# Kernel tuning notes

Measured on AMD Instinct MI355X. Metric: run time of the kernel, lower is better.

The kernel has to match this reference:

```python
"""Hybrid decoder block over all SEQ positions at once.

16 learned meta tokens (Hymba style) are prepended to the sequence. Each layer is one
pre-norm mixer sub-layer. A single combined input projection feeds two parallel causal
branches, each widened Mamba-style with a SiLU gate path:
  A) a multi-scale causal pooling mixer (PoolFormer style): trailing means over 2/4/8/16
     positions per channel group, minus the token, per-group linear map, per-channel scale;
  B) a chunked gated DeltaNet (Qwen3-Next style): short causal conv on q/k/v, L2-normalised
     q/k, per-head decay and beta, gated RMSNorm on the output.
Each branch is projected to D_MODEL, the branches are merged with per-channel sigmoid gates
(Griffin style), then one output projection and a residual add. A final RMSNorm follows and
the meta-token positions are dropped.

Inputs: x (BATCH, SEQ, D_MODEL) float32 plus learned parameters (stacked over DEPTH).
Output: (BATCH, SEQ, D_MODEL).
"""
import jax
import jax.numpy as jnp
from jax import lax
import numpy as np

D_MODEL = 2048
BATCH = 4
SEQ = 2048
DEPTH = 1

N_META = 16
POOL_GROUPS = 4
POOL_WINDOWS = (2, 4, 8, 16)
POOL_WIDTH = D_MODEL // 2
POOL_GROUP_DIM = POOL_WIDTH // POOL_GROUPS
DN_HEADS = 16
DN_HEAD_DIM = 128
DN_WIDTH = DN_HEADS * DN_HEAD_DIM
CONV_WIDTH = 4
CHUNK = 64
NORM_EPS = 1e-6
IN_SPLIT_SIZES = (POOL_WIDTH, POOL_WIDTH, DN_WIDTH, DN_WIDTH, DN_WIDTH, DN_WIDTH, DN_HEADS, DN_HEADS, D_MODEL, D_MODEL)
IN_COLS = 2 * POOL_WIDTH + 4 * DN_WIDTH + 2 * DN_HEADS + 2 * D_MODEL


def rmsnorm(x, w):
    xf = x.astype(jnp.float32)
    y = xf * lax.rsqrt(jnp.mean(xf * xf, axis=-1, keepdims=True) + NORM_EPS)
    return (y * w.astype(jnp.float32)).astype(x.dtype)


def l2norm(x):
    return x * lax.rsqrt(jnp.sum(x * x, axis=-1, keepdims=True) + NORM_EPS)


def causal_multiscale_pool(u, mix_w, scale):
    Bsz, L, _ = u.shape
    uf = u.astype(jnp.float32)
    csum = jnp.concatenate([jnp.zeros((Bsz, 1, POOL_WIDTH), jnp.float32), jnp.cumsum(uf, axis=1)], axis=1)
    t = jnp.arange(1, L + 1)
    pooled = []
    for gi, w in enumerate(POOL_WINDOWS):
        c = csum[..., gi * POOL_GROUP_DIM:(gi + 1) * POOL_GROUP_DIM]
        lag = jnp.pad(c, ((0, 0), (w, 0), (0, 0)))[:, :L + 1]
        cnt = jnp.minimum(t, w).astype(jnp.float32)[None, :, None]
        pooled.append((c[:, 1:] - lag[:, 1:]) / cnt)
    pooled = jnp.concatenate(pooled, axis=-1) - uf
    pooled = pooled.reshape(Bsz, L, POOL_GROUPS, POOL_GROUP_DIM)
    mixed = jnp.einsum('blgc,gcd->blgd', pooled, mix_w.astype(jnp.float32)).reshape(Bsz, L, POOL_WIDTH)
    return mixed * scale.astype(jnp.float32)


def causal_depthwise_conv_silu(x, w):
    K = w.shape[0]
    L = x.shape[1]
    xp = jnp.pad(x, ((0, 0), (K - 1, 0), (0, 0)))
    y = xp[:, K - 1:K - 1 + L] * w[K - 1]
    for kk in range(K - 1):
        y = y + xp[:, kk:kk + L] * w[kk]
    return jax.nn.silu(y)


def chunk_gated_delta_rule(q, k, v, beta, g):
    Bsz, Lp, H, Dk = q.shape
    Dv = v.shape[-1]
    N = Lp // CHUNK

    def to_chunks(t):
        return jnp.moveaxis(t.reshape((Bsz, N, CHUNK) + t.shape[2:]), 3, 1)

    q, k, v, beta, g = to_chunks(q), to_chunks(k), to_chunks(v), to_chunks(beta), to_chunks(g)
    gcum = jnp.cumsum(g, axis=-1)
    causal = jnp.tril(jnp.ones((CHUNK, CHUNK), bool))
    strict = jnp.tril(jnp.ones((CHUNK, CHUNK), bool), -1)
    diff = gcum[..., :, None] - gcum[..., None, :]
    decay = jnp.where(causal, jnp.exp(jnp.where(causal, diff, 0.0)), 0.0)
    k_beta = k * beta[..., None]
    v_beta = v * beta[..., None]
    lmat = jnp.where(strict, jnp.einsum('bhncd,bhnsd->bhncs', k_beta, k) * decay, 0.0)
    eye = jnp.eye(CHUNK, dtype=jnp.float32)
    tmat = lax.linalg.triangular_solve(eye + lmat, jnp.broadcast_to(eye, lmat.shape), left_side=True, lower=True)
    u_c = jnp.einsum('bhncs,bhnsd->bhncd', tmat, v_beta)
    w_c = jnp.einsum('bhncs,bhnsd->bhncd', tmat, k_beta * jnp.exp(gcum)[..., None])
    qk = jnp.where(causal, jnp.einsum('bhncd,bhnsd->bhncs', q, k) * decay, 0.0)
    q_dec = q * jnp.exp(gcum)[..., None]
    k_dec = k * jnp.exp(gcum[..., -1:] - gcum)[..., None]
    g_last = jnp.exp(gcum[..., -1])

    def step(S, xs):
        u_i, w_i, q_i, k_i, qk_i, gl_i = xs
        v_new = u_i - jnp.einsum('bhcd,bhde->bhce', w_i, S)
        o_i = jnp.einsum('bhcd,bhde->bhce', q_i, S) + jnp.einsum('bhcs,bhse->bhce', qk_i, v_new)
        S = S * gl_i[..., None, None] + jnp.einsum('bhcd,bhce->bhde', k_i, v_new)
        return S, o_i

    xs = tuple(jnp.moveaxis(t, 2, 0) for t in (u_c, w_c, q_dec, k_dec, qk, g_last))
    S0 = jnp.zeros((Bsz, H, Dk, Dv), jnp.float32)
    _, o = lax.scan(step, S0, xs)
    o = jnp.transpose(o, (1, 0, 3, 2, 4))
    return o.reshape(Bsz, Lp, H, Dv)


def gated_deltanet_branch(q, k, v, z, b, a, conv_w, A_log, dt_bias, norm_w):
    Bsz, L, _ = q.shape
    qkv = causal_depthwise_conv_silu(jnp.concatenate([q, k, v], axis=-1), conv_w)
    q, k, v = jnp.split(qkv.astype(jnp.float32), 3, axis=-1)
    heads = lambda t: t.reshape(Bsz, L, DN_HEADS, DN_HEAD_DIM)
    q = l2norm(heads(q)) * (DN_HEAD_DIM ** -0.5)
    k = l2norm(heads(k))
    v = heads(v)
    beta = jax.nn.sigmoid(b.astype(jnp.float32))
    g = -jnp.exp(A_log.astype(jnp.float32)) * jax.nn.softplus(a.astype(jnp.float32) + dt_bias.astype(jnp.float32))
    pad = (-N_META) % CHUNK
    front = lambda t: jnp.pad(t, ((0, 0), (pad, 0)) + ((0, 0),) * (t.ndim - 2))
    o = chunk_gated_delta_rule(front(q), front(k), front(v), front(beta), front(g))[:, pad:]
    o = rmsnorm(o, norm_w) * jax.nn.silu(heads(z.astype(jnp.float32)))
    return o.reshape(Bsz, L, DN_WIDTH)


def hybrid_layer(h, norm_w, w_in, conv_w, A_log, dt_bias, pool_mix, pool_scale, dn_norm_w, w_pool_out, w_dn_out, w_o):
    xn = rmsnorm(h, norm_w)
    proj = xn @ w_in
    splits = np.cumsum(IN_SPLIT_SIZES[:-1]).tolist()
    u_pool, z_pool, q, k, v, z_dn, b, a, gate_pool, gate_dn = jnp.split(proj, splits, axis=-1)
    y_pool = (causal_multiscale_pool(u_pool, pool_mix, pool_scale) * jax.nn.silu(z_pool.astype(jnp.float32))).astype(h.dtype)
    y_dn = gated_deltanet_branch(q, k, v, z_dn, b, a, conv_w, A_log, dt_bias, dn_norm_w).astype(h.dtype)
    merged = jax.nn.sigmoid(gate_pool) * (y_pool @ w_pool_out) + jax.nn.sigmoid(gate_dn) * (y_dn @ w_dn_out)
    return h + merged @ w_o


def setup_inputs(seed: int = 0) -> dict:
    key = jax.random.key(seed)
    ks = jax.random.split(key, 14)
    nrm = jax.random.normal
    x = nrm(ks[0], (BATCH, SEQ, D_MODEL), jnp.float32)
    meta_tokens = nrm(ks[1], (N_META, D_MODEL), jnp.float32)
    norm_w = 1.0 + 0.02 * nrm(ks[2], (DEPTH, D_MODEL), jnp.float32)
    w_in = nrm(ks[3], (DEPTH, D_MODEL, IN_COLS), jnp.float32) * D_MODEL ** -0.5
    conv_w = nrm(ks[4], (DEPTH, CONV_WIDTH, 3 * DN_WIDTH), jnp.float32) * CONV_WIDTH ** -0.5
    A_log = jnp.log(jax.random.uniform(ks[5], (DEPTH, DN_HEADS), jnp.float32, minval=1.0, maxval=16.0))
    dt = jnp.exp(jax.random.uniform(ks[6], (DEPTH, DN_HEADS), jnp.float32, minval=float(np.log(1e-3)), maxval=float(np.log(1e-1))))
    dt_bias = dt + jnp.log(-jnp.expm1(-dt))
    pool_mix = nrm(ks[7], (DEPTH, POOL_GROUPS, POOL_GROUP_DIM, POOL_GROUP_DIM), jnp.float32) * POOL_GROUP_DIM ** -0.5
    pool_scale = 1.0 + 0.02 * nrm(ks[8], (DEPTH, POOL_WIDTH), jnp.float32)
    dn_norm_w = 1.0 + 0.02 * nrm(ks[9], (DEPTH, DN_HEAD_DIM), jnp.float32)
    w_pool_out = nrm(ks[10], (DEPTH, POOL_WIDTH, D_MODEL), jnp.float32) * POOL_WIDTH ** -0.5
    w_dn_out = nrm(ks[11], (DEPTH, DN_WIDTH, D_MODEL), jnp.float32) * DN_WIDTH ** -0.5
    w_o = nrm(ks[12], (DEPTH, D_MODEL, D_MODEL), jnp.float32) * D_MODEL ** -0.5
    final_norm_w = 1.0 + 0.02 * nrm(ks[13], (D_MODEL,), jnp.float32)
    return {"x": x, "meta_tokens": meta_tokens, "norm_w": norm_w, "w_in": w_in, "conv_w": conv_w,
            "A_log": A_log, "dt_bias": dt_bias, "pool_mix": pool_mix, "pool_scale": pool_scale,
            "dn_norm_w": dn_norm_w, "w_pool_out": w_pool_out, "w_dn_out": w_dn_out, "w_o": w_o,
            "final_norm_w": final_norm_w}


def reference(x, meta_tokens, norm_w, w_in, conv_w, A_log, dt_bias, pool_mix, pool_scale, dn_norm_w, w_pool_out, w_dn_out, w_o, final_norm_w):
    Bsz = x.shape[0]
    meta = jnp.broadcast_to(meta_tokens.astype(x.dtype)[None], (Bsz, N_META, D_MODEL))
    h = jnp.concatenate([meta, x], axis=1)
    for i in range(DEPTH):
        h = hybrid_layer(h, norm_w[i], w_in[i], conv_w[i], A_log[i], dt_bias[i], pool_mix[i], pool_scale[i],
                         dn_norm_w[i], w_pool_out[i], w_dn_out[i], w_o[i])
    return rmsnorm(h[:, N_META:], final_norm_w)
```

## Files before the change

### kernel.hip

```cpp
#define MIX 0
#include <hip/hip_runtime.h>
#include <cstdint>
#include <cstdio>

typedef unsigned short bf16_t;
__device__ __forceinline__ float bf2f(bf16_t v) { return __uint_as_float(((unsigned)v) << 16); }
__device__ __forceinline__ bf16_t f2bf(float f) { unsigned u = __float_as_uint(f); return (bf16_t)((u + 0x7fffu + ((u >> 16) & 1u)) >> 16); }
__device__ __forceinline__ float sigmoidf_(float x) { return 1.f / (1.f + __expf(-x)); }
__device__ __forceinline__ float siluf_(float x) { return x / (1.f + __expf(-x)); }
__device__ __forceinline__ float softplusf_(float x) { return x > 20.f ? x : log1pf(__expf(x)); }

constexpr int DM = 2048, NB = 4, SEQ = 2048, NMETA = 16, LEXT = SEQ + NMETA;
constexpr int PW = 1024, PGD = 256, NH = 16, HD = 128, DNW = 2048, CHUNK = 64, NCH = 33, PADF = 48;
constexpr int INC = 14368;
constexpr int C_U = 0, C_ZP = 1024, C_Q = 2048, C_ZD = 8192, C_B = 10240, C_GP = 10272;
constexpr int MTOK = NB * SEQ;
constexpr int MROWS = MTOK + NMETA;
constexpr int MPAD = 8448;
constexpr int NPAD1 = 14592;
constexpr int YLD = 3072;
constexpr float EPS = 1e-6f;
constexpr int NUNITS = NB * NH * NCH;

constexpr size_t MiB = 1u << 20;
// ... 387 lines not shown
    PG8_STAGE(PG8_SB(0, 0), cB, voffB); PG8_STAGE(PG8_SB(0, 1), cB + hstepB, voffB); PG8_STAGE(PG8_SA(0, 0), cA, voffA); PG8_STAGE(PG8_SA(0, 1), cA + hstepA, voffA);
    if (wr == 1) PG8_BAR;
    PG8_WAIT_V(2); PG8_BAR;
    PG8_STAGE(PG8_SB(1, 0), cB + kstep, voffB); PG8_STAGE(PG8_SA(1, 0), cA + kstep, voffA); PG8_STAGE(PG8_SB(1, 1), cB + hstepB + kstep, voffB);
    PG8_WAIT_V(6); PG8_BAR;
    for (;;) {
        const bool has_next = S.next(ui + 1, nxt);
        const char* nA = has_next ? PG8_UA(nxt) : cA; const char* nB = has_next ? PG8_UB(nxt) : cB;
        const int nt = cur.nt;
        for (int t = 0; t < nt; t += 2) {
            const bool last = (t == nt - 2);
            const char* a1 = cA + (size_t)(t + 1) * kstep;
            const char* a2 = last ? nA : cA + (size_t)(t + 2) * kstep; const char* b2 = last ? nB : cB + (size_t)(t + 2) * kstep;
            const char* a3 = a2 + kstep; const char* b3 = b2 + kstep;
            PG8_LDB(B0, 0, 0); PG8_LDB(B1, 0, 1); PG8_SCHED; PG8_LDA(At, 0, 0); PG8_STAGE(PG8_SA(1, 1), a1 + hstepA, voffA);
            PG8_WAIT_V(8); PG8_WAIT_L(0); PG8_BAR; PG8_MMA(0, 0, At, B0); PG8_MMA(0, 1, At, B1); PG8_BAR; PG8_SCHED;
            PG8_LDA(At, 0, 1); PG8_STAGE(PG8_SB(0, 0), b2, voffB); PG8_STAGE(PG8_SB(0, 1), b2 + hstepB, voffB); PG8_STAGE(PG8_SA(0, 0), a2, voffA);
            PG8_WAIT_V(8); PG8_WAIT_L(0); PG8_BAR; PG8_MMA(1, 0, At, B0); PG8_MMA(1, 1, At, B1); PG8_BAR; PG8_SCHED;
            PG8_LDB(B0, 1, 0); PG8_LDB(B1, 1, 1); PG8_SCHED; PG8_LDA(At, 1, 0); PG8_STAGE(PG8_SA(0, 1), a2 + hstepA, voffA);
            PG8_WAIT_V(8); PG8_WAIT_L(0); PG8_BAR; PG8_MMA(0, 0, At, B0); PG8_MMA(0, 1, At, B1); PG8_BAR; PG8_SCHED;
            PG8_LDA(At, 1, 1); PG8_STAGE(PG8_SB(1, 0), b3, voffB); PG8_STAGE(PG8_SB(1, 1), b3 + hstepB, voffB); PG8_STAGE(PG8_SA(1, 0), a3, voffA);
            PG8_WAIT_V(8); PG8_WAIT_L(0); PG8_BAR; PG8_MMA(1, 0, At, B0); PG8_MMA(1, 1, At, B1); PG8_BAR; PG8_SCHED;
        }
        if constexpr (ALIGN_EPI) { if (wr == 0) PG8_BAR; }
        E(acc, cur, wr, wc, fr, fq);
        if (!has_next) break;
        if (E.reset_after(cur)) {
#pragma unroll
            for (int a = 0; a < 2; ++a)
#pragma unroll
                for (int b = 0; b < 2; ++b)
#pragma unroll
                    for (int m = 0; m < 4; ++m)
#pragma unroll
                        for (int n = 0; n < 2; ++n) acc[a][b][m][n] = (f32x4){0.f, 0.f, 0.f, 0.f};
        }
        cur = nxt; cA = nA; cB = nB; ++ui;
        if constexpr (ALIGN_EPI) { if (wr == 1) PG8_BAR; }
    }
    PG8_WAIT_V(0);
    if constexpr (!ALIGN_EPI) { if (wr == 0) PG8_BAR; }
    PG8_BAR;
#undef PG8_SA
#undef PG8_SB
#undef PG8_STAGE
#undef PG8_LDA
#undef PG8_LDB
#undef PG8_MMA
#undef PG8_WAIT_V
#undef PG8_WAIT_L
#undef PG8_BAR
#undef PG8_SCHED
#undef PG8_UA
#undef PG8_UB
}
}
#ifndef DUP_MASK
#define DUP_MASK 0
#endif
#ifndef SIMPLE_PREP
#define SIMPLE_PREP 0
#endif
#ifndef PREP_PROBE
#define PREP_PROBE 0
#endif
#ifndef SIMPLE_SCAN
#define SIMPLE_SCAN 0
#endif
constexpr int NWAVES = 8;
constexpr int RING_OFF = 0, RING_BYTES = 131072;
constexpr int LDSCTL_OFF = RING_BYTES, MISC_OFF = LDSCTL_OFF + 320;
constexpr int XTRA_OFF = RING_BYTES + 1024;
constexpr int LDS_BYTES = 147456;
constexpr int CW_BAR = 4096;

#define GAS __attribute__((address_space(1)))
#define LAS __attribute__((address_space(3)))
typedef unsigned v4u __attribute__((ext_vector_type(4)));
typedef float f32x4 __attribute__((ext_vector_type(4)));
typedef GAS unsigned gu32;
#define LDS_WAIT() asm volatile("s_waitcnt lgkmcnt(0)" ::: "memory")
#define VM_WAIT() asm volatile("s_waitcnt vmcnt(0)" ::: "memory")
__device__ __forceinline__ unsigned pk2(float lo, float hi) { return (unsigned)f2bf(lo) | ((unsigned)f2bf(hi) << 16); }

#define XB_TMO      128
#define XB_XCNT(j)  (256  + 64 * (j))
#define XB_XSUB(j)  (1280 + 64 * (j))
#define XB_XGEN(j)  (2304 + 64 * (j))
#define XB_TOP      3328
#define XB_TOPGEN   3392
#define XCD_BAR_WORDS 3456
#define XB_SPIN_CAP (1u << 18)
__device__ __forceinline__ unsigned xb_ld(unsigned* p)              { return __hip_atomic_load(p, __ATOMIC_RELAXED, __HIP_MEMORY_SCOPE_AGENT); }
__device__ __forceinline__ unsigned xb_add(unsigned* p, unsigned v) { return __hip_atomic_fetch_add(p, v, __ATOMIC_RELAXED, __HIP_MEMORY_SCOPE_AGENT); }
__device__ __forceinline__ unsigned xb_xcc_id() { return (unsigned)__builtin_amdgcn_s_getreg((3 << 11) | 20) & 0xFu; }
#define XB_SPIN(cond, bar) do { unsigned _sp = 0; while (cond) { __builtin_amdgcn_s_sleep(1); \
    if ((++_sp & 255u) == 0u) { if (xb_ld(&(bar)[XB_TMO])) break; if (_sp > XB_SPIN_CAP) { atomicAdd(&(bar)[XB_TMO], 1u); break; } } } } while (0)
struct XcdBarrier { unsigned* bar; unsigned x; volatile LAS unsigned* st; };
__device__ __forceinline__ XcdBarrier xcd_barrier_post(unsigned* bar, volatile LAS unsigned* st) {
    XcdBarrier b; b.bar = bar; b.x = xb_xcc_id(); b.st = st;
    if (threadIdx.x == 0) (void)xb_add(&bar[XB_XCNT(b.x)], 1u);
    return b;
}
__device__ __forceinline__ void xcd_barrier_complete(unsigned* bar, unsigned x, unsigned& nloc, unsigned& nx) {
    const unsigned G = gridDim.x * gridDim.y * gridDim.z;
    unsigned sum, cnt, mine, sp = 0u;
    for (;;) {
        sum = 0u; cnt = 0u; mine = 0u;
#pragma unroll
        for (unsigned j = 0; j < 16; ++j) { const unsigned c = xb_ld(&bar[XB_XCNT(j)]); sum += c; cnt += (c > 0u) ? 1u : 0u; mine = (j == x) ? c : mine; }
        if (sum == G) break;
        __builtin_amdgcn_s_sleep(1);
        if ((++sp & 255u) == 0u) { if (xb_ld(&bar[XB_TMO])) break; if (sp > XB_SPIN_CAP) { atomicAdd(&bar[XB_TMO], 1u); break; } }
    }
    nloc = mine > 0u ? mine : 1u; nx = cnt > 0u ? cnt : 1u;
}
__device__ __forceinline__ void xcd_barrier(const XcdBarrier& b) {
    asm volatile("s_waitcnt vmcnt(0)" ::: "memory");
    __syncthreads();
    if (threadIdx.x == 0) {
        unsigned* bar = b.bar;
        __builtin_amdgcn_s_waitcnt(0);
        unsigned nloc = b.st[0], nx = b.st[1];
        if (nloc == 0u) { xcd_barrier_complete(bar, b.x, nloc, nx); b.st[0] = nloc; b.st[1] = nx; }
        const unsigned old = xb_add(&bar[XB_XSUB(b.x)], 1u);
        const unsigned gen = old / nloc;
        if (old + 1u == (gen + 1u) * nloc) {
            __builtin_amdgcn_fence(__ATOMIC_RELEASE, "agent");
            asm volatile("s_waitcnt vmcnt(0)" ::: "memory");
            const unsigned og = xb_add(&bar[XB_TOP], 1u);
            const unsigned tg = og / nx;
            if (og + 1u == (tg + 1u) * nx) xb_add(&bar[XB_TOPGEN], 1u);
            else XB_SPIN(xb_ld(&bar[XB_TOPGEN]) == tg, bar);
            __builtin_amdgcn_fence(__ATOMIC_ACQUIRE, "agent");
            xb_add(&bar[XB_XGEN(b.x)], 1u);
            asm volatile("s_waitcnt vmcnt(0)" ::: "memory");
        } else {
            XB_SPIN(xb_ld(&bar[XB_XGEN(b.x)]) == gen, bar);
            __builtin_amdgcn_fence(__ATOMIC_ACQUIRE, "agent");
            asm volatile("s_waitcnt vmcnt(0)" ::: "memory");
        }
    }
    __syncthreads();
}

struct Args { const float* in[14]; float* out; unsigned char* ws; int ph_lo, ph_hi; };

struct Frame {
    LAS unsigned char* lds; int tid, lane, wave, vcu, G;
};

__device__ __forceinline__ void p0_transpose_item(const float* __restrict__ W, int N, int k0, int n0, bf16_t* __restrict__ WT, int ldt, int dn0, int koff, LAS float* scr, int lane) {
#pragma unroll 8
    for (int i = 0; i < 32; ++i) { const int kk = 2 * i + (lane >> 5); scr[kk * 33 + (lane & 31)] = W[(size_t)(k0 + kk) * N + n0 + (lane & 31)]; }
    LDS_WAIT(); asm volatile("" ::: "memory");
    const int c = lane & 7;
#pragma unroll
    for (int j = 0; j < 4; ++j) { const int n = (lane >> 3) + 8 * j; const LAS float* s = scr + (8 * c) * 33 + n;
        v4u o; o.x = pk2(s[0 * 33], s[1 * 33]); o.y = pk2(s[2 * 33], s[3 * 33]); o.z = pk2(s[4 * 33], s[5 * 33]); o.w = pk2(s[6 * 33], s[7 * 33]);
        *(v4u*)(WT + (size_t)(dn0 + n) * ldt + koff + k0 + 8 * c) = o; }
    LDS_WAIT(); asm volatile("" ::: "memory");
}
__device__ __forceinline__ void p0_prologue(Frame& F, const Args& a) {
    unsigned char* ws = a.ws;
    bf16_t *WinT = (bf16_t*)(ws + WS_WINT), *W2T = (bf16_t*)(ws + WS_W2T), *WoT = (bf16_t*)(ws + WS_WOT), *MixT = (bf16_t*)(ws + WS_MIXT), *XN = (bf16_t*)(ws + WS_XN);
    LAS float* scr = (LAS float*)(F.lds + RING_OFF + F.wave * 16384);
    const int gw = F.vcu * NWAVES + F.wave, NGW = F.G * NWAVES;
    constexpr int I_IN = (DM / 64) * (INC / 32), I_PO = (PW / 64) * (DM / 32), I_DN = (DNW / 64) * (DM / 32), I_WO = (DM / 64) * (DM / 32), I_MX = 4 * (PGD / 64) * (PGD / 32);
    constexpr int NITEMS = I_IN + I_PO + I_DN + I_WO + I_MX;
    for (int it = gw; it < NITEMS; it += NGW) {
        int r = it;
        if (r < I_IN) { const int nblk = INC / 32, kb = r / nblk, nb = r % nblk, n0 = 32 * nb;
            const int dn0 = n0 < C_B ? n0 : (n0 < C_GP ? 14336 + (n0 - C_B) : n0 - 32);
            p0_transpose_item(a.in[3], INC, 64 * kb, n0, WinT, DM, dn0, 0, scr, F.lane); continue; } r -= I_IN;
        if (r < I_PO) { const int nblk = DM / 32, kb = r / nblk, nb = r % nblk; p0_transpose_item(a.in[10], DM, 64 * kb, 32 * nb, W2T, YLD, 32 * nb, 0, scr, F.lane); continue; } r -= I_PO;
        if (r < I_DN) { const int nblk = DM / 32, kb = r / nblk, nb = r % nblk; p0_transpose_item(a.in[11], DM, 64 * kb, 32 * nb, W2T, YLD, 32 * nb, 1024, scr, F.lane); continue; } r -= I_DN;
        if (r < I_WO) { const int nblk = DM / 32, kb = r / nblk, nb = r % nblk; p0_transpose_item(a.in[12], DM, 64 * kb, 32 * nb, WoT, DM, 32 * nb, 0, scr, F.lane); continue; } r -= I_WO;
        { const int g = r / 32, rr = r % 32, kb = rr / 8, nb = rr % 8;
          p0_transpose_item(a.in[7] + (size_t)g * PGD * PGD, PGD, 64 * kb, 32 * nb, MixT + (size_t)g * PGD * PGD, PGD, 32 * nb, 0, scr, F.lane); }
    }
    const float* nw = a.in[2];
    for (int r = gw; r < MPAD + (NPAD1 - INC); r += NGW) {
        if (r >= MROWS) { bf16_t* o = r < MPAD ? XN + (size_t)r * DM : WinT + (size_t)(INC + (r - MPAD)) * DM;
#pragma unroll
            for (int j = 0; j < 4; ++j) *(v4u*)(o + 8 * F.lane + 512 * j) = (v4u){0u, 0u, 0u, 0u};
            continue; }
        const float* src = r < MTOK ? a.in[0] + (size_t)r * DM : a.in[1] + (size_t)(r - MTOK) * DM;
        f32x4 v[8]; float s = 0.f;
#pragma unroll
        for (int j = 0; j < 8; ++j) { v[j] = *(const f32x4*)(src + 4 * F.lane + 256 * j); s += (v[j].x * v[j].x + v[j].y * v[j].y) + (v[j].z * v[j].z + v[j].w * v[j].w); }
        const float rs = rsqrtf(wave_sum(s) * (1.f / DM) + EPS);
        unsigned long long* o8 = (unsigned long long*)(XN + (size_t)r * DM) + F.lane;
#pragma unroll
        for (int j = 0; j < 8; ++j) { const f32x4 w = *(const f32x4*)(nw + 4 * F.lane + 256 * j);
            o8[64 * j] = (unsigned long long)pk2(v[j].x * rs * w.x, v[j].y * rs * w.y) | ((unsigned long long)pk2(v[j].z * rs * w.z, v[j].w * rs * w.w) << 32); }
    }
}

template <int WIN>
__device__ __forceinline__ void p2_pool_item(const bf16_t* __restrict__ U, bf16_t* __restrict__ PO, int g, int rb, int c) {
    const int b = rb >> 8, t0 = (rb & 255) * 8, col = g * 256 + c * 8;
    pg8::u32x4 raw[WIN + 7];
#pragma unroll
    for (int j = 0; j < WIN + 7; ++j) { const int t = t0 - (WIN - 1) + j; const int row = t >= 0 ? b * SEQ + t : MTOK + NMETA + t; raw[j] = *(const pg8::u32x4*)(U + (size_t)row * 1024 + col); }
    f32x4 s0 = (f32x4){0.f, 0.f, 0.f, 0.f}, s1 = s0;
#pragma unroll
    for (int j = 0; j < WIN - 1; ++j) { f32x4 x0, x1; pg8::unpack8(raw[j], x0, x1); s0 += x0; s1 += x1; }
    constexpr float inv = 1.f / (float)WIN;
#pragma unroll
    for (int i = 0; i < 8; ++i) { f32x4 x0, x1; pg8::unpack8(raw[WIN - 1 + i], x0, x1); s0 += x0; s1 += x1;
        *(pg8::u32x4*)(PO + (size_t)(b * SEQ + t0 + i) * 1024 + col) = pg8::pack8(s0 * inv - x0, s1 * inv - x1);
        f32x4 y0, y1; pg8::unpack8(raw[i], y0, y1); s0 -= y0; s1 -= y1; }
}
__device__ __forceinline__ void p2_pool(Frame& F, const Args& a) {
    const bf16_t* U = (const bf16_t*)(a.ws + WS_U); bf16_t* PO = (bf16_t*)(a.ws + WS_POOLED);
    const int gw = F.vcu * NWAVES + F.wave, NGW = F.G * NWAVES;
    for (int wi = gw; wi < 4 * 512; wi += NGW) {
        const int g = wi >> 9, rb = (wi & 511) * 2 + (F.lane >> 5), c = F.lane & 31;
        if (g == 0) p2_pool_item<2>(U, PO, 0, rb, c); else if (g == 1) p2_pool_item<4>(U, PO, 1, rb, c); else if (g == 2) p2_pool_item<8>(U, PO, 2, rb, c); else p2_pool_item<16>(U, PO, 3, rb, c);
    }
}
__device__ __forceinline__ void p2_chunk_prep_simple(Frame& F, const Args& a) {
    const bf16_t* QKV = (const bf16_t*)(a.ws + WS_QKV); const float* BA = (const float*)(a.ws + WS_BA);
    const float *conv_w = a.in[4], *A_log = a.in[5], *dt_bias = a.in[6];
    bf16_t *NW = (bf16_t*)(a.ws + WS_CH_NW), *UU = (bf16_t*)(a.ws + WS_CH_U), *QD = (bf16_t*)(a.ws + WS_CH_QD), *KDT = (bf16_t*)(a.ws + WS_CH_KDT), *QK = (bf16_t*)(a.ws + WS_CH_QK);
    float* GL = (float*)(a.ws + WS_CH_GL);
    LAS float* sm = (LAS float*)(F.lds + RING_OFF);
    LAS float *q = sm, *k = q + 8192, *v = k + 8192, *Am = v + 8192, *Tm = Am + 4096;
    LAS float *beta = (LAS float*)(F.lds + XTRA_OFF), *gc = beta + 64;
    const int tid = F.tid, lane = F.lane, wv = F.wave;
    for (int cu = F.vcu; cu < NUNITS; cu += F.G) {
        const int n = cu % NCH, bh = cu / NCH, h = bh % NH, b = bh / NH, p0 = CHUNK * n - PADF;
        for (int idx = tid; idx < 64 * 384; idx += 512) {
            const int i = idx / 384, c3 = idx % 384, which = c3 >> 7, d = c3 & 127, col = which * 2048 + h * HD + d, p = p0 + i;
            float val = 0.f;
            if (p >= 0) { float s = 0.f;
                for (int kk = 0; kk < 4; ++kk) { const int pp = p - 3 + kk; if (pp >= 0) s += conv_w[kk * 6144 + col] * bf2f(QKV[(size_t)ext_row(b, pp) * 6144 + col]); }
                val = siluf_(s); }
            (which == 0 ? q : which == 1 ? k : v)[i * 128 + d] = val;
        }
        if (tid < 64) { const int p = p0 + tid; float be = 0.f, g = 0.f;
            if (p >= 0) { const int r = ext_row(b, p); be = sigmoidf_(BA[(size_t)r * 32 + h]); g = -__expf(A_log[h]) * softplusf_(BA[(size_t)r * 32 + 16 + h] + dt_bias[h]); }
            beta[tid] = be; gc[tid] = g; }
        __syncthreads();
        if (tid == 0) { float s = 0.f; for (int i = 0; i < 64; ++i) { s += gc[i]; gc[i] = s; } }
        for (int r = wv; r < 128; r += 8) {
            LAS float* row = (r < 64 ? q + r * 128 : k + (r - 64) * 128);
            const float a0 = row[lane], a1 = row[lane + 64];
            const float rs = rsqrtf(wave_sum(a0 * a0 + a1 * a1) + EPS) * (r < 64 ? 0.08838834764831845f : 1.f);
            row[lane] = a0 * rs; row[lane + 64] = a1 * rs;
        }
        __syncthreads();
        bf16_t* oQK = QK + (size_t)cu * 4096;
        for (int idx = tid; idx < 4096; idx += 512) {
            const int i = idx >> 6, j = idx & 63; float akk = 0.f, aqk = 0.f;
            if (j <= i) { for (int d = 0; d < 128; ++d) { const float kj = k[j * 128 + d]; akk += k[i * 128 + d] * kj; aqk += q[i * 128 + d] * kj; }
                const float dec = __expf(gc[i] - gc[j]); akk *= beta[i] * dec; aqk *= dec; }
            Am[idx] = j < i ? akk : 0.f; oQK[idx] = f2bf(j <= i ? aqk : 0.f);
        }
        __syncthreads();
        if (tid < 64) { const int c = tid;
            for (int i = 0; i < 64; ++i) { float s = (i == c) ? 1.f : 0.f; for (int j = c; j < i; ++j) s -= Am[i * 64 + j] * Tm[j * 64 + c]; Tm[i * 64 + c] = (i >= c) ? s : 0.f; } }
        __syncthreads();
        bf16_t *oNW = NW + (size_t)cu * 8192, *oU = UU + (size_t)cu * 8192, *oQD = QD + (size_t)cu * 8192, *oKDT = KDT + (size_t)cu * 8192;
        const float gl = gc[63];
        for (int idx = tid; idx < 8192; idx += 512) {
            const int i = idx >> 7, d = idx & 127; float su = 0.f, sw = 0.f;
            for (int j = 0; j <= i; ++j) { const float t = Tm[i * 64 + j] * beta[j]; su += t * v[j * 128 + d]; sw += t * __expf(gc[j]) * k[j * 128 + d]; }
            oU[d * 64 + i] = f2bf(su); oNW[idx] = f2bf(-sw);
            oQD[idx] = f2bf(q[idx] * __expf(gc[i]));
            oKDT[d * 64 + i] = f2bf(k[idx] * __expf(gl - gc[i]));
        }
        if (tid == 0) GL[cu] = __expf(gl);
        __syncthreads();
    }
}

typedef short bf16x8_t __attribute__((ext_vector_type(8)));
typedef unsigned u32x2_t __attribute__((ext_vector_type(2)));
typedef unsigned u32x4_t __attribute__((ext_vector_type(4)));
__device__ __forceinline__ u32x2_t pack4bf(f32x4 v) { u32x2_t r; r.x = pg8::cvt_pk_bf16(v[0], v[1]); r.y = pg8::cvt_pk_bf16(v[2], v[3]); return r; }

constexpr int QS_LD = 272, KT_LD = 144, AM_LD = 68;
constexpr int L_QS = 0, L_KS = 17408, L_KT = 34816, L_VT = 53248, L_AM = 71680, L_TM = 89088, L_TB = 106496, L_TW = 115712, L_XS = 124928;
static_assert(L_XS + 3 * 1152 <= RING_BYTES, "chunk-prep LDS map");
__device__ __forceinline__ int ktoff(int d, int chunk) { return d * KT_LD + ((chunk ^ ((d >> 3) & 7)) << 4); }
struct PrepRaw { pg8::u32x4 x[11]; float pb, pa; };
template <int SKIP>
__device__ __forceinline__ void p2_chunk_prep_fast(Frame& F, const Args& a) {
    const bf16_t* QKV = (const bf16_t*)(a.ws + WS_QKV); const float* BA = (const float*)(a.ws + WS_BA);
    const float *conv_w = a.in[4], *A_log = a.in[5], *dt_bias = a.in[6];
    bf16_t *NW = (bf16_t*)(a.ws + WS_CH_NW), *UT = (bf16_t*)(a.ws + WS_CH_U), *QD = (bf16_t*)(a.ws + WS_CH_QD), *KDT = (bf16_t*)(a.ws + WS_CH_KDT), *QK = (bf16_t*)(a.ws + WS_CH_QK);
    float* GL = (float*)(a.ws + WS_CH_GL);
    LAS unsigned char* L = F.lds + RING_OFF;
    LAS float *Am = (LAS float*)(L + L_AM), *Tm = (LAS float*)(L + L_TM);
    LAS float *beta = (LAS float*)(F.lds + XTRA_OFF), *gc = beta + 64;
    const int w = F.wave;
    const int which = w >> 1; const bool cvt = w < 6;
    const int u_lo = (33 * F.vcu) / 4, u_hi = F.G == 256 ? (33 * (F.vcu + 1)) / 4 : 0;
#define PREP_LOAD(R, cu_) do { const int n_ = (cu_) % NCH, bh_ = (cu_) / NCH, h_ = bh_ % NH, b_ = bh_ / NH, colx = (which < 3 ? which : 2) * 2048 + h_ * HD + d8; \
        _Pragma("unroll") for (int j = 0; j < 11; ++j) { int pp = CHUNK * n_ - PADF + 8 * ib - 3 + j; pp = pp < 0 ? 0 : pp; (R).x[j] = *(const pg8::u32x4*)(QKV + (size_t)ext_row(b_, pp) * 6144 + colx); } \
        { int pl = CHUNK * n_ - PADF + lane; pl = pl < 0 ? 0 : pl; const float* bp = BA + (size_t)ext_row(b_, pl) * 32 + h_; (R).pb = bp[0]; (R).pa = bp[16]; } } while (0)
    LAS float* cw = (LAS float*)(F.lds + XTRA_OFF + 1024);
    PrepRaw raw; int hcur = -1;
    { const int lane = F.lane, fr = lane & 15, fq = lane >> 4, ib = (4 * w + fq) & 7, d8 = 8 * fr; if (u_lo < u_hi) PREP_LOAD(raw, u_lo); }
    for (int cu = u_lo; cu < u_hi; ++cu) {
        int lane = F.lane; asm volatile("" : "+v"(lane));
        const int fr = lane & 15, fq = lane >> 4, tid = w * 64 + lane, ib = (4 * w + fq) & 7, d8 = 8 * fr;
        const int n = cu % NCH, bh = cu / NCH, h = bh % NH, b = bh / NH, p0 = CHUNK * n - PADF;
        if (h != hcur) { hcur = h; for (int i = tid; i < 4 * 384; i += 512) { const int kk = i / 384, c = i % 384; cw[i] = conv_w[kk * 6144 + (c >> 7) * 2048 + h * HD + (c & 127)]; } __syncthreads(); }
        if (cvt && !(SKIP & 1)) {
            if (n == 0) {
#pragma unroll
                for (int j = 0; j < 11; ++j) { const bool ok = p0 + 8 * ib - 3 + j >= 0; raw.x[j].x = ok ? raw.x[j].x : 0u; raw.x[j].y = ok ? raw.x[j].y : 0u; raw.x[j].z = ok ? raw.x[j].z : 0u; raw.x[j].w = ok ? raw.x[j].w : 0u; } }
            f32x4 cwr[8];
#pragma unroll
            for (int kk = 0; kk < 4; ++kk) { cwr[2 * kk] = *(const LAS f32x4*)(cw + kk * 384 + which * 128 + d8); cwr[2 * kk + 1] = *(const LAS f32x4*)(cw + kk * 384 + which * 128 + d8 + 4); }
#pragma unroll
            for (int hb = 0; hb < 2; ++hb) {
                unsigned tr[4][4];
#pragma unroll
                for (int i4 = 0; i4 < 4; ++i4) { const int ii = 4 * hb + i4;
                    float v[8];
#pragma unroll
                    for (int j = 0; j < 8; ++j) v[j] = 0.f;
#pragma unroll
                    for (int kk = 0; kk < 4; ++kk) { f32x4 x0, x1; pg8::unpack8(raw.x[ii + kk], x0, x1);
#pragma unroll
                        for (int j = 0; j < 4; ++j) { v[j] += cwr[2 * kk][j] * x0[j]; v[4 + j] += cwr[2 * kk + 1][j] * x1[j]; } }
#pragma unroll
                    for (int j = 0; j < 8; ++j) v[j] = v[j] * pg8::fast_sigmoid(v[j]);
                    if (which < 2) { float ss = 0.f;
#pragma unroll
                        for (int j = 0; j < 8; ++j) ss += v[j] * v[j];
                        ss += __shfl_xor(ss, 1); ss += __shfl_xor(ss, 2); ss += __shfl_xor(ss, 4); ss += __shfl_xor(ss, 8);
                        const float rs = rsqrtf(ss + EPS) * (which == 0 ? 0.08838834764831845f : 1.f);
#pragma unroll
                        for (int j = 0; j < 8; ++j) v[j] *= rs; }
                    const pg8::u32x4 pk = pg8::pack8((f32x4){v[0], v[1], v[2], v[3]}, (f32x4){v[4], v[5], v[6], v[7]});
                    if (which < 2) *(LAS pg8::u32x4*)(L + (which == 0 ? L_QS : L_KS) + (8 * ib + ii) * QS_LD + d8 * 2) = pk;
                    tr[i4][0] = pk.x; tr[i4][1] = pk.y; tr[i4][2] = pk.z; tr[i4][3] = pk.w;
                }
                if (which >= 1) { LAS unsigned char* T = L + (which == 1 ? L_KT : L_VT) + 8 * hb;
#pragma unroll
                    for (int dj = 0; dj < 8; ++dj) { u32x2_t o; const int q = dj >> 1;
                        if (dj & 1) { o.x = (tr[0][q] >> 16) | (tr[1][q] & 0xffff0000u); o.y = (tr[2][q] >> 16) | (tr[3][q] & 0xffff0000u); }
                        else { o.x = (tr[0][q] & 0xffffu) | (tr[1][q] << 16); o.y = (tr[2][q] & 0xffffu) | (tr[3][q] << 16); }
                        *(LAS u32x2_t*)(T + ktoff(d8 + dj, ib)) = o; } }
            }
        }
        if (w == 7) {
            const int p = p0 + lane; float be = 0.f, g = 0.f;
            if (p >= 0) { be = sigmoidf_(raw.pb); g = -__expf(A_log[h]) * softplusf_(raw.pa + dt_bias[h]); }
#pragma unroll
            for (int o = 1; o < 64; o <<= 1) { const float t = __shfl_up(g, o); if (lane >= o) g += t; }
            beta[lane] = be; gc[lane] = g;
        }
        __syncthreads();
        PREP_LOAD(raw, cu + 1 < u_hi ? cu + 1 : cu);
        const float gl = gc[63];
        if (!(SKIP & 2)) {
            const int kind = w >> 2, ti = w & 3;
            bf16x8_t af[4];
#pragma unroll
// ... 164 lines not shown
            acc[n2] = vw ? (f32x4){__uint_as_float(u0_ << 16), __uint_as_float(u0_ & 0xffff0000u), __uint_as_float(u1_ << 16), __uint_as_float(u1_ & 0xffff0000u)} : (f32x4){0.f, 0.f, 0.f, 0.f}; } \
        _Pragma("unroll") for (int ks = 0; ks < 4; ++ks) _Pragma("unroll") for (int n2 = 0; n2 < 2; ++n2) \
            acc[n2] = __builtin_amdgcn_mfma_f32_16x16x32_bf16((ops).a[ks], *(const LAS bf16x8_t*)(ST + (16 * n2 + fr) * ST_LD + (32 * ks + 8 * fq) * 2), acc[n2], 0, 0, 0); \
        if (vw) { _Pragma("unroll") for (int n2 = 0; n2 < 2; ++n2) *(LAS u32x2_t*)(VT + (16 * n2 + fr) * VT_LD + (16 * mt + 4 * fq) * 2) = pack4bf(acc[n2]); } \
        __syncthreads(); \
        bf16x8_t bV[2][2]; \
        _Pragma("unroll") for (int n2 = 0; n2 < 2; ++n2) _Pragma("unroll") for (int ks = 0; ks < 2; ++ks) bV[n2][ks] = *(const LAS bf16x8_t*)(VT + (16 * n2 + fr) * VT_LD + (32 * ks + 8 * fq) * 2); \
        if (!vw) { _Pragma("unroll") for (int n2 = 0; n2 < 2; ++n2) _Pragma("unroll") for (int ks = 0; ks < 2; ++ks) acc[n2] = __builtin_amdgcn_mfma_f32_16x16x32_bf16((ops).x[ks], bV[n2][ks], acc[n2], 0, 0, 0); \
            if ((n_) > 0 && PROBE != 2) { bf16_t* op = O + (size_t)(b * SEQ + 64 * ((n_) - 1) + 16 * mt + 4 * fq) * DNW + h * HD + 32 * s + fr; \
                _Pragma("unroll") for (int n2 = 0; n2 < 2; ++n2) _Pragma("unroll") for (int r = 0; r < 4; ++r) op[(size_t)r * DNW + 16 * n2] = f2bf(acc[n2][r]); } } \
        _Pragma("unroll") for (int n2 = 0; n2 < 2; ++n2) { accS[n2] = accS[n2] * (ops).gl; \
            _Pragma("unroll") for (int ks = 0; ks < 2; ++ks) accS[n2] = __builtin_amdgcn_mfma_f32_16x16x32_bf16((ops).kd[ks], bV[n2][ks], accS[n2], 0, 0, 0); \
            *(LAS u32x2_t*)(ST + (16 * n2 + fr) * ST_LD + (16 * w + 4 * fq) * 2) = pack4bf(accS[n2]); } \
        __syncthreads(); } while (0)
        ScanOps opA, opB, opC;
        SCAN_LOAD(opA, 0); SCAN_LOAD(opB, 1);
        for (int n = 0; n < NCH; n += 3) {
            SCAN_LOAD(opC, n + 2); SCAN_STEP(opA, n);
            SCAN_LOAD(opA, n + 3 < NCH ? n + 3 : NCH - 1); SCAN_STEP(opB, n + 1);
            SCAN_LOAD(opB, n + 4 < NCH ? n + 4 : NCH - 1); SCAN_STEP(opC, n + 2);
        }
#undef SCAN_LOAD
#undef SCAN_STEP
    }
}

__device__ __forceinline__ void p3b_gnorm(Frame& F, const Args& a) {
    const bf16_t *O = (const bf16_t*)(a.ws + WS_O), *SZD = (const bf16_t*)(a.ws + WS_SZD); bf16_t* Y = (bf16_t*)(a.ws + WS_Y); const float* w = a.in[9];
    const int gw = F.vcu * NWAVES + F.wave, NGW = F.G * NWAVES, lane = F.lane;
    const f32x4 w0 = *(const f32x4*)(w + 8 * (lane & 15)), w1 = *(const f32x4*)(w + 8 * (lane & 15) + 4);
    for (int r = gw; r < MTOK; r += NGW) {
        pg8::u32x4 ov[4], zv[4];
#pragma unroll
        for (int j = 0; j < 4; ++j) { ov[j] = *(const pg8::u32x4*)(O + (size_t)r * DNW + 512 * j + 8 * lane); zv[j] = *(const pg8::u32x4*)(SZD + (size_t)r * DNW + 512 * j + 8 * lane); }
#pragma unroll
        for (int j = 0; j < 4; ++j) { f32x4 o0, o1, z0, z1; pg8::unpack8(ov[j], o0, o1); pg8::unpack8(zv[j], z0, z1);
            float ss = (o0[0] * o0[0] + o0[1] * o0[1]) + (o0[2] * o0[2] + o0[3] * o0[3]) + (o1[0] * o1[0] + o1[1] * o1[1]) + (o1[2] * o1[2] + o1[3] * o1[3]);
            ss += __shfl_xor(ss, 1); ss += __shfl_xor(ss, 2); ss += __shfl_xor(ss, 4); ss += __shfl_xor(ss, 8);
            const float rs = rsqrtf(ss * (1.f / HD) + EPS);
            *(pg8::u32x4*)(Y + (size_t)r * YLD + 1024 + 512 * j + 8 * lane) = pg8::pack8(o0 * rs * w0 * z0, o1 * rs * w1 * z1); }
    }
}

__device__ __forceinline__ void p6_final(Frame& F, const Args& a) {
    const float* w = a.in[13]; float* out = a.out;
    const int gw = F.vcu * NWAVES + F.wave, NGW = F.G * NWAVES;
    for (int r = gw; r < MTOK; r += NGW) {
        float* row = out + (size_t)r * DM;
        f32x4 v[8]; float s = 0.f;
#pragma unroll
        for (int j = 0; j < 8; ++j) { v[j] = *(const f32x4*)(row + 4 * F.lane + 256 * j); s += (v[j].x * v[j].x + v[j].y * v[j].y) + (v[j].z * v[j].z + v[j].w * v[j].w); }
        const float rs = rsqrtf(wave_sum(s) * (1.f / DM) + EPS);
#pragma unroll
        for (int j = 0; j < 8; ++j) { const f32x4 ww = *(const f32x4*)(w + 4 * F.lane + 256 * j); *(f32x4*)(row + 4 * F.lane + 256 * j) = v[j] * rs * ww; }
    }
}

struct PoolMixOrder {
    int G, c;
    __device__ bool next(int i, pg8::Unit& u) const { const int L = i * G + c; if (L >= 128) return false; u.pm = L >> 2; u.pn = L & 3; u.aoff = (L & 3) * 256; u.boff = 0; u.nt = 4; u.mode = 0; return true; }
};
struct MergeOrder {
    pg8::StaticOrder so;
    __device__ bool next(int i, pg8::Unit& u) const { if (!so.next(i >> 1, u)) return false; if ((i & 1) == 0) { u.nt = 16; u.mode = 0; } else { u.aoff = 1024; u.boff = 1024; u.nt = 32; u.mode = 1; } return true; }
};

constexpr int NPHASE = 8;
__global__ void __launch_bounds__(NWAVES * 64, 2) mega_fwd(Args args) {
    extern __shared__ __attribute__((aligned(16))) unsigned char lds[];
    Frame F;
    F.lds = (LAS unsigned char*)lds;
    F.tid = threadIdx.x; F.lane = F.tid & 63; F.wave = __builtin_amdgcn_readfirstlane(F.tid >> 6);
    F.G = gridDim.x; { const int bx = blockIdx.x; F.vcu = (F.G % 8 == 0) ? (bx % 8) * (F.G / 8) + bx / 8 : bx; }
    unsigned char* ws = args.ws;
    for (int u = F.tid; u < (LDS_BYTES - LDSCTL_OFF) / 4; u += NWAVES * 64) ((LAS unsigned*)(F.lds + LDSCTL_OFF))[u] = 0u;
    __syncthreads();
    const int lo = args.ph_lo, hi = args.ph_hi;
    XcdBarrier bar; bar.bar = (unsigned*)(ws + WS_CTL) + CW_BAR; bar.x = 0; bar.st = nullptr;
    if (hi - lo > 1 || DUP_MASK) bar = xcd_barrier_post((unsigned*)(ws + WS_CTL) + CW_BAR, (volatile LAS unsigned*)(F.lds + MISC_OFF) + 8);
#define DUP(k) ((DUP_MASK >> (k)) & 1)
#define PHASE(k, ...) do { if (lo <= (k) && (k) < hi) { __VA_ARGS__ if (DUP(k)) { xcd_barrier(bar); __VA_ARGS__ } if ((k) + 1 < hi) xcd_barrier(bar); } } while (0)
    PHASE(0, p0_prologue(F, args););
    PHASE(1, {
        pg8::Gemm g{(const bf16_t*)(ws + WS_XN), (const bf16_t*)(ws + WS_WINT), DM, DM}; pg8::StaticOrder S; S.init(MPAD / 256, NPAD1 / 256, DM / 64, F.G, (int)blockIdx.x);
        pg8::EpiProj E{(bf16_t*)(ws + WS_U), (bf16_t*)(ws + WS_SZP), (bf16_t*)(ws + WS_QKV), (bf16_t*)(ws + WS_SZD), (bf16_t*)(ws + WS_GATES), (float*)(ws + WS_BA)};
        pg8::gemm_phase<pg8::EpiProj, pg8::StaticOrder, true>(F.lds + RING_OFF, g, S, E); });
    PHASE(2, p2_pool(F, args); if (SIMPLE_PREP) p2_chunk_prep_simple(F, args); else { if (PREP_PROBE) p2_chunk_prep_fast<PREP_PROBE>(F, args); p2_chunk_prep_fast<0>(F, args); });
    #ifndef SCAN_PROBE
#define SCAN_PROBE 0
#endif
    PHASE(3, if (SIMPLE_SCAN) p3_scan_simple(F, args); else { if (SCAN_PROBE) p3_scan_fast<SCAN_PROBE>(F, args); p3_scan_fast<0>(F, args); });
    PHASE(4, {
        p3b_gnorm(F, args);
        pg8::Gemm g{(const bf16_t*)(ws + WS_POOLED), (const bf16_t*)(ws + WS_MIXT), PW, PGD}; PoolMixOrder S{F.G, F.vcu};
        pg8::EpiPoolMix E{(bf16_t*)(ws + WS_Y), (const bf16_t*)(ws + WS_SZP), args.in[8]};
        pg8::gemm_phase<pg8::EpiPoolMix, PoolMixOrder, false>(F.lds + RING_OFF, g, S, E); });
    PHASE(5, {
        pg8::Gemm g{(const bf16_t*)(ws + WS_Y), (const bf16_t*)(ws + WS_W2T), YLD, YLD}; MergeOrder S; S.so.init(MTOK / 256, DM / 256, 0, F.G, (int)blockIdx.x);
        pg8::EpiMerge E{(const bf16_t*)(ws + WS_GATES), (bf16_t*)(ws + WS_MERGED)};
        pg8::gemm_phase<pg8::EpiMerge, MergeOrder, false>(F.lds + RING_OFF, g, S, E); });
    PHASE(6, {
        pg8::Gemm g{(const bf16_t*)(ws + WS_MERGED), (const bf16_t*)(ws + WS_WOT), DM, DM}; pg8::StaticOrder S; S.init(MTOK / 256, DM / 256, DM / 64, F.G, (int)blockIdx.x);
        pg8::EpiResid E{args.in[0], args.out};
        pg8::gemm_phase<pg8::EpiResid, pg8::StaticOrder, false>(F.lds + RING_OFF, g, S, E); });
    PHASE(7, p6_final(F, args););
#undef PHASE
#undef DUP
}
#ifndef MIX
#define MIX 0
#endif
#ifndef NAIVE_MASK
#define NAIVE_MASK 0
#endif
#ifndef FUSE
#define FUSE 1
#endif
extern "C" void kernel_launch(void* const* d_in, const int* in_sizes, int n_in, void* d_out, int out_size, void* d_ws, size_t ws_size, hipStream_t stream) {
    static int grid = 0;
    if (grid == 0) {
        if (n_in != 14 || in_sizes[0] != MTOK * DM || out_size != MTOK * DM || ws_size < WS_END) { fprintf(stderr, "kernel_launch: unexpected shapes / workspace (%zu < %zu); nothing launched\n", ws_size, (size_t)WS_END); grid = -1; return; }
        int dev = 0, cus = 0;
        if (hipGetDevice(&dev) != hipSuccess || hipDeviceGetAttribute(&cus, hipDeviceAttributeMultiprocessorCount, dev) != hipSuccess) { grid = -1; return; }
        if (hipFuncSetAttribute((const void*)mega_fwd, hipFuncAttributeMaxDynamicSharedMemorySize, LDS_BYTES) != hipSuccess) { fprintf(stderr, "kernel_launch: hipFuncSetAttribute failed\n"); grid = -1; return; }
#if MIX
        if (hipFuncSetAttribute((const void*)nv_chunk_prep, hipFuncAttributeMaxDynamicSharedMemorySize, 140 * 1024) != hipSuccess) { grid = -1; return; }
#endif
        (void)hipGetLastError();
        grid = cus;
    }
    if (grid < 0) return;
    if (hipMemsetAsync((char*)d_ws + WS_CTL, 0, CTL_ZERO_BYTES, stream) != hipSuccess) return;
    Args a{};
    for (int i = 0; i < 14; ++i) a.in[i] = (const float*)d_in[i];
    a.out = (float*)d_out; a.ws = (unsigned char*)d_ws;
#if !MIX
    a.ph_lo = 0; a.ph_hi = NPHASE;
    hipLaunchKernelGGL(mega_fwd, dim3(grid), dim3(NWAVES * 64), LDS_BYTES, stream, a);
#else
    const float *x = a.in[0], *meta = a.in[1], *norm_w = a.in[2], *w_in = a.in[3], *conv_w = a.in[4], *A_log = a.in[5], *dt_bias = a.in[6], *pool_mix = a.in[7], *pool_scale = a.in[8],
                *dn_norm_w = a.in[9], *w_pool_out = a.in[10], *w_dn_out = a.in[11], *w_o = a.in[12], *final_norm_w = a.in[13];
    unsigned char* ws = (unsigned char*)d_ws; float* out = (float*)d_out;
    bf16_t *XN = (bf16_t*)(ws + WS_XN), *U = (bf16_t*)(ws + WS_U), *SZP = (bf16_t*)(ws + WS_SZP), *QKV = (bf16_t*)(ws + WS_QKV), *SZD = (bf16_t*)(ws + WS_SZD), *GATES = (bf16_t*)(ws + WS_GATES);
    float* BA = (float*)(ws + WS_BA);
    bf16_t *Y = (bf16_t*)(ws + WS_Y), *PO = (bf16_t*)(ws + WS_POOLED), *O = (bf16_t*)(ws + WS_O), *MG = (bf16_t*)(ws + WS_MERGED);
    bf16_t *cNW = (bf16_t*)(ws + WS_CH_NW), *cU = (bf16_t*)(ws + WS_CH_U), *cQD = (bf16_t*)(ws + WS_CH_QD), *cKDT = (bf16_t*)(ws + WS_CH_KDT), *cQK = (bf16_t*)(ws + WS_CH_QK);
    float* cGL = (float*)(ws + WS_CH_GL);
    int s = 0;
    while (s < NPHASE) {
        if (!((NAIVE_MASK >> s) & 1)) {
            int e = s + 1;
            if (FUSE) while (e < NPHASE && !((NAIVE_MASK >> e) & 1)) ++e;
            a.ph_lo = s; a.ph_hi = e;
            hipLaunchKernelGGL(mega_fwd, dim3(grid), dim3(NWAVES * 64), LDS_BYTES, stream, a);
            s = e; continue;
        }
        switch (s) {
        case 0: nv_prep<<<1024, 256, 0, stream>>>(x, meta, norm_w, XN); break;
        case 1: nv_gemm<EpiProj><<<dim3((INC + 127) / 128, (MROWS + 127) / 128), 256, 0, stream>>>(XN, DM, w_in, INC, MROWS, INC, DM, EpiProj{U, SZP, QKV, SZD, GATES, BA}); break;
        case 2: nv_pool<<<MTOK * PW / 256, 256, 0, stream>>>(U, PO);
                nv_chunk_prep<<<NUNITS, 256, 140 * 1024, stream>>>(QKV, BA, conv_w, A_log, dt_bias, cNW, cU, cQD, cKDT, cQK, cGL); break;
        case 3: nv_chunk_scan<<<NB * NH, 128, 0, stream>>>(cNW, cU, cQD, cKDT, cQK, cGL, O); break;
        case 4: nv_gnorm<<<MTOK * NH / 4, 256, 0, stream>>>(O, SZD, dn_norm_w, Y);
                for (int g = 0; g < 4; ++g)
                    nv_gemm<EpiPool><<<dim3(2, MTOK / 128), 256, 0, stream>>>(PO + g * PGD, PW, pool_mix + (size_t)g * PGD * PGD, PGD, MTOK, PGD, PGD, EpiPool{Y, SZP, pool_scale, g, 0});
                break;
        case 5: nv_gemm<EpiG2a><<<dim3(DM / 128, MTOK / 128), 256, 0, stream>>>(Y, YLD, w_pool_out, DM, MTOK, DM, PW, EpiG2a{out, GATES});
// ... 9 lines not shown
```

Measured before the change: 987.6 us.

## Split padded input projection into main GEMM plus skinny MFMA tail units

The input-projection GEMM previously ran over padded M (8448 rows, including the 16 meta rows) and padded N (14592 columns, including the 32 beta/alpha columns). It now covers only the 8192 token rows and 14336 full columns with 256x256 tiles. A new skinny MFMA routine computes the leftover pieces, the 32 beta/alpha columns for all tokens and the meta-token rows for the needed output columns, by splitting K across waves and reducing through LDS. This removes wasted work on padded tile rows and columns, but adds a serial skinny pass with block syncs ahead of the main GEMM. Meta rows appear to be computed only for the U, QKV and BA columns, which assumes the other columns are not needed for meta positions.

Measured after the change: 968.8 us. About the same (-1.9%).

```diff
diff --git a/kernel.hip b/kernel.hip
--- a/kernel.hip
+++ b/kernel.hip
@@ -493,6 +493,10 @@
 #define LDS_WAIT() asm volatile("s_waitcnt lgkmcnt(0)" ::: "memory")
 #define VM_WAIT() asm volatile("s_waitcnt vmcnt(0)" ::: "memory")
 __device__ __forceinline__ unsigned pk2(float lo, float hi) { return (unsigned)f2bf(lo) | ((unsigned)f2bf(hi) << 16); }
+typedef short bf16x8_t __attribute__((ext_vector_type(8)));
+typedef unsigned u32x2_t __attribute__((ext_vector_type(2)));
+typedef unsigned u32x4_t __attribute__((ext_vector_type(4)));
+__device__ __forceinline__ u32x2_t pack4bf(f32x4 v) { u32x2_t r; r.x = pg8::cvt_pk_bf16(v[0], v[1]); r.y = pg8::cvt_pk_bf16(v[2], v[3]); return r; }
 
 #define XB_TMO      128
 #define XB_XCNT(j)  (256  + 64 * (j))
@@ -608,6 +612,65 @@
     }
 }
 
+
+template <int NMT>
+__device__ __forceinline__ void skinny_unit(Frame& F, const bf16_t* __restrict__ Arows, const bf16_t* __restrict__ Brows, f32x4 (&res)[2], int& orow, int& ocol) {
+    const int w = F.wave, lane = F.lane, fr = lane & 15, fq = lane >> 4;
+    f32x4 acc[NMT][2];
+#pragma unroll
+    for (int m = 0; m < NMT; ++m) { acc[m][0] = (f32x4){0.f, 0.f, 0.f, 0.f}; acc[m][1] = acc[m][0]; }
+    const bf16_t* ap = Arows + (size_t)fr * DM + 256 * w + 8 * fq; const bf16_t* bp = Brows + (size_t)fr * DM + 256 * w + 8 * fq;
+    bf16x8_t af[NMT][8], bfr[2][8];
+#pragma unroll
+    for (int ks = 0; ks < 8; ++ks) {
+#pragma unroll
+        for (int m = 0; m < NMT; ++m) af[m][ks] = *(const bf16x8_t*)(ap + (size_t)(16 * m) * DM + 32 * ks);
+#pragma unroll
+        for (int n2 = 0; n2 < 2; ++n2) bfr[n2][ks] = *(const bf16x8_t*)(bp + (size_t)(16 * n2) * DM + 32 * ks); }
+#pragma unroll
+    for (int ks = 0; ks < 8; ++ks)
+#pragma unroll
+        for (int m = 0; m < NMT; ++m)
+#pragma unroll
+            for (int n2 = 0; n2 < 2; ++n2) acc[m][n2] = __builtin_amdgcn_mfma_f32_16x16x32_bf16(af[m][ks], bfr[n2][ks], acc[m][n2], 0, 0, 0);
+    LAS float* P = (LAS float*)(F.lds + RING_OFF);
+#pragma unroll
+    for (int m = 0; m < NMT; ++m)
+#pragma unroll
+        for (int n2 = 0; n2 < 2; ++n2)
+#pragma unroll
+            for (int r = 0; r < 4; ++r) P[(((w * NMT + m) * 2 + n2) * 4 + r) * 64 + lane] = acc[m][n2][r];
+    __syncthreads();
+    const int t = F.tid, m = NMT == 2 ? (t >> 8) & 1 : 0, n2 = (t >> 7) & 1, rp = (t >> 6) & 1, l2 = t & 63;
+    float s0 = 0.f, s1 = 0.f;
+    if (t < 256 * NMT) {
+#pragma unroll
+        for (int ww = 0; ww < 8; ++ww) { s0 += P[(((ww * NMT + m) * 2 + n2) * 4 + 2 * rp) * 64 + l2]; s1 += P[(((ww * NMT + m) * 2 + n2) * 4 + 2 * rp + 1) * 64 + l2]; } }
+    res[0] = (f32x4){s0, s1, 0.f, 0.f}; orow = 16 * m + 4 * (l2 >> 4) + 2 * rp; ocol = 16 * n2 + (l2 & 15);
+    __syncthreads();
+}
+__device__ __forceinline__ void p1_skinny(Frame& F, const Args& a) {
+    unsigned char* ws = a.ws;
+    const bf16_t *XN = (const bf16_t*)(ws + WS_XN), *WinT = (const bf16_t*)(ws + WS_WINT);
+    bf16_t *U = (bf16_t*)(ws + WS_U), *QKV = (bf16_t*)(ws + WS_QKV); float* BA = (float*)(ws + WS_BA);
+    constexpr int N_TOK = MTOK / 32, N_META = (1024 + 6144 + 32) / 32;
+    for (int u = F.vcu; u < N_TOK + N_META; u += F.G) {
+        f32x4 res[2]; int orow, ocol;
+        if (u < N_TOK) {
+            skinny_unit<2>(F, XN + (size_t)(32 * u) * DM, WinT + (size_t)14336 * DM, res, orow, ocol);
+            if (F.tid < 512) { BA[(size_t)(32 * u + orow) * 32 + ocol] = res[0][0]; BA[(size_t)(32 * u + orow + 1) * 32 + ocol] = res[0][1]; }
+        } else {
+            const int j = u - N_TOK;
+            const int wrow = j < 32 ? 32 * j : (j < 224 ? 2048 + 32 * (j - 32) : 14336);
+            skinny_unit<1>(F, XN + (size_t)MTOK * DM, WinT + (size_t)wrow * DM, res, orow, ocol);
+            if (F.tid < 256) {
+#pragma unroll
+                for (int q = 0; q < 2; ++q) { const size_t r = (size_t)(MTOK + orow + q); const float v = res[0][q];
+                    if (j < 32) U[r * 1024 + 32 * j + ocol] = f2bf(v); else if (j < 224) QKV[r * 6144 + 32 * (j - 32) + ocol] = f2bf(v); else BA[r * 32 + ocol] = v; } }
+        }
+    }
+}
+
 template <int WIN>
 __device__ __forceinline__ void p2_pool_item(const bf16_t* __restrict__ U, bf16_t* __restrict__ PO, int g, int rb, int c) {
     const int b = rb >> 8, t0 = (rb & 255) * 8, col = g * 256 + c * 8;
@@ -687,10 +750,6 @@
     }
 }
 
-typedef short bf16x8_t __attribute__((ext_vector_type(8)));
-typedef unsigned u32x2_t __attribute__((ext_vector_type(2)));
-typedef unsigned u32x4_t __attribute__((ext_vector_type(4)));
-__device__ __forceinline__ u32x2_t pack4bf(f32x4 v) { u32x2_t r; r.x = pg8::cvt_pk_bf16(v[0], v[1]); r.y = pg8::cvt_pk_bf16(v[2], v[3]); return r; }
 
 constexpr int QS_LD = 272, KT_LD = 144, AM_LD = 68;
 constexpr int L_QS = 0, L_KS = 17408, L_KT = 34816, L_VT = 53248, L_AM = 71680, L_TM = 89088, L_TB = 106496, L_TW = 115712, L_XS = 124928;
@@ -1021,7 +1080,8 @@
 #define PHASE(k, ...) do { if (lo <= (k) && (k) < hi) { __VA_ARGS__ if (DUP(k)) { xcd_barrier(bar); __VA_ARGS__ } if ((k) + 1 < hi) xcd_barrier(bar); } } while (0)
     PHASE(0, p0_prologue(F, args););
     PHASE(1, {
-        pg8::Gemm g{(const bf16_t*)(ws + WS_XN), (const bf16_t*)(ws + WS_WINT), DM, DM}; pg8::StaticOrder S; S.init(MPAD / 256, NPAD1 / 256, DM / 64, F.G, (int)blockIdx.x);
+        p1_skinny(F, args);
+        pg8::Gemm g{(const bf16_t*)(ws + WS_XN), (const bf16_t*)(ws + WS_WINT), DM, DM}; pg8::StaticOrder S; S.init(MTOK / 256, 14336 / 256, DM / 64, F.G, (int)blockIdx.x);
         pg8::EpiProj E{(bf16_t*)(ws + WS_U), (bf16_t*)(ws + WS_SZP), (bf16_t*)(ws + WS_QKV), (bf16_t*)(ws + WS_SZD), (bf16_t*)(ws + WS_GATES), (float*)(ws + WS_BA)};
         pg8::gemm_phase<pg8::EpiProj, pg8::StaticOrder, true>(F.lds + RING_OFF, g, S, E); });
     PHASE(2, p2_pool(F, args); if (SIMPLE_PREP) p2_chunk_prep_simple(F, args); else { if (PREP_PROBE) p2_chunk_prep_fast<PREP_PROBE>(F, args); p2_chunk_prep_fast<0>(F, args); });
```
